# Performance work log

Measured on AMD Instinct MI355X. Metric: run time of the kernel, lower is better.

## Reference

```python
"""Hybrid streaming-encoder block: parallel head groups (Hymba-style) mixing a Mamba-2 SSD group
and a stick-breaking attention group, sandwich RMSNorm, dense SwiGLU channel mixer.

Inputs:  x (BATCH, SEQ, D_MODEL) float32 plus per-layer parameters stacked on a leading DEPTH axis.
Output:  (BATCH, SEQ, D_MODEL).
"""
import math
import jax, jax.numpy as jnp
from jax import lax
import numpy as np

D_MODEL = 1024
BATCH = 8
SEQ = 2048
DEPTH = 1

CHUNK = 64
Q_BLOCK = 128

SSD_HEADS = 8
SSD_HEAD_DIM = 64
D_SSD = SSD_HEADS * SSD_HEAD_DIM
SSD_GROUPS = 2
SSD_STATE = 128
CONV_WIDTH = 4
D_CONV = D_SSD + 2 * SSD_GROUPS * SSD_STATE

SB_HEADS = 8
SB_HEAD_DIM = 64
D_SB = SB_HEADS * SB_HEAD_DIM

D_MIX = D_SSD + D_SB
D_IN_PROJ = D_SSD + D_CONV + SSD_HEADS + 3 * D_SB

D_FF = int(math.ceil(8 * D_MODEL / 3 / 256) * 256)
EPS = 1e-6


def rms_norm(x, g):
    xf = x.astype(jnp.float32)
    y = xf * lax.rsqrt(jnp.mean(xf * xf, axis=-1, keepdims=True) + EPS)
    return (y * g.astype(jnp.float32)).astype(x.dtype)


def causal_depthwise_conv(u, w, b):
    k = w.shape[0]
    out = lax.conv_general_dilated(
        u, w[:, None, :].astype(u.dtype), window_strides=(1,), padding=[(k - 1, 0)],
        dimension_numbers=("NWC", "WIO", "NWC"), feature_group_count=u.shape[-1])
    return out + b.astype(u.dtype)


def segsum(a):
    t = a.shape[-1]
    cs = jnp.cumsum(a, axis=-1)
    diff = cs[..., :, None] - cs[..., None, :]
    mask = jnp.tril(jnp.ones((t, t), dtype=bool))
    return jnp.where(mask, diff, -jnp.inf)


def ssd_scan(xs, dt, a, bm, cm):
    b_, seq, n_heads, p = xs.shape
    g, n = bm.shape[-2:]
    r = n_heads // g
    c = seq // CHUNK
    x = (xs * dt[..., None]).reshape(b_, c, CHUNK, g, r, p)
    adt = (dt * a).reshape(b_, c, CHUNK, g, r).transpose(0, 3, 4, 1, 2)
    bc = bm.reshape(b_, c, CHUNK, g, n)
    cc = cm.reshape(b_, c, CHUNK, g, n)
    a_cs = jnp.cumsum(adt, axis=-1)
    decay_in = jnp.exp(segsum(adt))
    cb = jnp.einsum("bclgn,bcsgn->bgcls", cc, bc)
    y_diag = jnp.einsum("bgcls,bgrcls,bcsgrp->bclgrp", cb, decay_in, x)
    decay_states = jnp.exp(a_cs[..., -1:] - a_cs)
    chunk_states = jnp.einsum("bclgn,bgrcl,bclgrp->bcgrpn", bc, decay_states, x)
    chunk_decay = jnp.exp(a_cs[..., -1])

    def step(state, inp):
        s_c, d_c = inp
        return state * d_c[..., None, None] + s_c, state

    init = jnp.zeros_like(chunk_states[:, 0])
    _, prev = lax.scan(step, init, (jnp.moveaxis(chunk_states, 1, 0), jnp.moveaxis(chunk_decay, -1, 0)))
    prev = jnp.moveaxis(prev, 0, 1)
    y_off = jnp.einsum("bclgn,bcgrpn,bgrcl->bclgrp", cc, prev, jnp.exp(a_cs))
    return (y_diag + y_off).reshape(b_, seq, n_heads, p)


def stick_breaking_attention(q, k, v):
    seq, d = q.shape[2], q.shape[3]
    scale = 1.0 / math.sqrt(d)
    outs = []
    for i in range(seq // Q_BLOCK):
        start = i * Q_BLOCK
        end = start + Q_BLOCK
        kb = k[:, :, :end]
        vb = v[:, :, :end]
        z = jnp.einsum("bhqd,bhkd->bhqk", q[:, :, start:end], kb).astype(jnp.float32) * scale
        t_idx = start + jnp.arange(Q_BLOCK)
        s_idx = jnp.arange(end)
        strict = s_idx[None, :] < t_idx[:, None]
        log_1mb = jnp.where(strict, jax.nn.log_sigmoid(-z), 0.0)
        after = lax.cumsum(log_1mb, axis=3, reverse=True) - log_1mb
        w = jnp.where(strict, jnp.exp(jax.nn.log_sigmoid(z) + after), 0.0)
        outs.append(jnp.einsum("bhqk,bhkd->bhqd", w.astype(vb.dtype), vb))
    return jnp.concatenate(outs, axis=2)


def setup_inputs(seed: int = 0) -> dict:
    key = jax.random.key(seed)
    ks = jax.random.split(key, 20)
    f32 = jnp.float32

    def gain(k, n):
        return 1.0 + 0.02 * jax.random.normal(k, (DEPTH, n), f32)

    x = jax.random.normal(ks[0], (BATCH, SEQ, D_MODEL), f32)
    w_in = jax.random.normal(ks[1], (DEPTH, D_MODEL, D_IN_PROJ), f32) * D_MODEL ** -0.5
    conv_w = jax.random.normal(ks[2], (DEPTH, CONV_WIDTH, D_CONV), f32) * CONV_WIDTH ** -0.5
    conv_b = 0.02 * jax.random.normal(ks[3], (DEPTH, D_CONV), f32)
    dt0 = jnp.exp(jax.random.uniform(ks[4], (DEPTH, SSD_HEADS), f32, math.log(1e-3), math.log(1e-1)))
    dt_bias = dt0 + jnp.log(-jnp.expm1(-dt0))
    a_log = jnp.log(jax.random.uniform(ks[5], (DEPTH, SSD_HEADS), f32, 1.0, 16.0))
    d_skip = 1.0 + 0.1 * jax.random.normal(ks[6], (DEPTH, SSD_HEADS), f32)
    w_out = jax.random.normal(ks[7], (DEPTH, D_MIX, D_MODEL), f32) * D_MIX ** -0.5
    w_gate = jax.random.normal(ks[8], (DEPTH, D_MODEL, D_FF), f32) * D_MODEL ** -0.5
    w_up = jax.random.normal(ks[9], (DEPTH, D_MODEL, D_FF), f32) * D_MODEL ** -0.5
    w_down = jax.random.normal(ks[10], (DEPTH, D_FF, D_MODEL), f32) * D_FF ** -0.5
    return {
        "x": x,
        "pre_mix_gain": gain(ks[11], D_MODEL),
        "w_in": w_in,
        "conv_w": conv_w,
        "conv_b": conv_b,
        "dt_bias": dt_bias,
        "a_log": a_log,
        "d_skip": d_skip,
        "ssd_norm_gain": gain(ks[12], D_SSD),
        "sb_norm_gain": gain(ks[13], D_SB),
        "w_out": w_out,
        "post_mix_gain": gain(ks[14], D_MODEL),
        "pre_ffn_gain": gain(ks[15], D_MODEL),
        "w_gate": w_gate,
        "w_up": w_up,
        "w_down": w_down,
        "post_ffn_gain": gain(ks[16], D_MODEL),
    }


def reference(x, pre_mix_gain, w_in, conv_w, conv_b, dt_bias, a_log, d_skip, ssd_norm_gain,
              sb_norm_gain, w_out, post_mix_gain, pre_ffn_gain, w_gate, w_up, w_down, post_ffn_gain):
    b_, seq, _ = x.shape
    splits = np.cumsum([D_SSD, D_CONV, SSD_HEADS, D_SB, D_SB]).tolist()
    for layer in range(DEPTH):
        h = rms_norm(x, pre_mix_gain[layer])
        proj = h @ w_in[layer]
        z, xbc, dt_raw, q, k, v = jnp.split(proj, splits, axis=-1)

        xbc = jax.nn.silu(causal_depthwise_conv(xbc, conv_w[layer], conv_b[layer]))
        xs, bm, cm = jnp.split(xbc, [D_SSD, D_SSD + SSD_GROUPS * SSD_STATE], axis=-1)
        xs = xs.astype(jnp.float32).reshape(b_, seq, SSD_HEADS, SSD_HEAD_DIM)
        bm = bm.astype(jnp.float32).reshape(b_, seq, SSD_GROUPS, SSD_STATE)
        cm = cm.astype(jnp.float32).reshape(b_, seq, SSD_GROUPS, SSD_STATE)
        dt = jax.nn.softplus(dt_raw.astype(jnp.float32) + dt_bias[layer].astype(jnp.float32))
        a = -jnp.exp(a_log[layer].astype(jnp.float32))
        y = ssd_scan(xs, dt, a, bm, cm) + d_skip[layer].astype(jnp.float32)[:, None] * xs
        y = y.reshape(b_, seq, D_SSD) * jax.nn.silu(z.astype(jnp.float32))
        y = rms_norm(y.reshape(b_, seq, SSD_GROUPS, D_SSD // SSD_GROUPS),
                     ssd_norm_gain[layer].reshape(SSD_GROUPS, D_SSD // SSD_GROUPS))
        y_ssd = y.reshape(b_, seq, D_SSD).astype(x.dtype)

        def heads(t):
            return t.reshape(b_, seq, SB_HEADS, SB_HEAD_DIM).transpose(0, 2, 1, 3)
        o = stick_breaking_attention(heads(q), heads(k), heads(v)).transpose(0, 2, 1, 3)
        o = rms_norm(o, sb_norm_gain[layer].reshape(SB_HEADS, SB_HEAD_DIM))
        y_sb = o.reshape(b_, seq, D_SB).astype(x.dtype)

        mix = jnp.concatenate([y_ssd, y_sb], axis=-1) @ w_out[layer]
        x = x + rms_norm(mix, post_mix_gain[layer])

        h = rms_norm(x, pre_ffn_gain[layer])
        f = (jax.nn.silu(h @ w_gate[layer]) * (h @ w_up[layer])) @ w_down[layer]
        x = x + rms_norm(f, post_ffn_gain[layer])
    return x
```

## Files before the change

### kernel.hip

```cpp
#define REPMASK 0
#include <hip/hip_runtime.h>
#include <hip/hip_cooperative_groups.h>
#include <cstdio>
#include <cstdint>
namespace cg = cooperative_groups;
#ifndef REPMASK
#define REPMASK 0
#endif

constexpr int NB = 8, SEQ = 2048, DM = 1024, M = NB * SEQ;
constexpr int DIN = 3080;
constexpr int N1 = 3072;
constexpr int PZ = 0, PX = 512, PQ = 1536, PK = 2048, PV = 2560;
constexpr int DFF = 2816, N3 = 2 * DFF;
constexpr int NH = 8, HD = 64, NST = 128, CH = 64, NCH = SEQ / CH;
constexpr float EPS = 1e-6f;
constexpr float LOG2E = 1.4426950408889634f;
constexpr float QSCALE = 0.125f * LOG2E;

constexpr size_t MiB = 1u << 20;
constexpr size_t WS_W1 = 0, WS_W2 = 6 * MiB, WS_W3 = 8 * MiB, WS_W4 = 19 * MiB;
constexpr size_t WS_DT = 25 * MiB;
constexpr size_t WS_CD = 25 * MiB + 512 * 1024;
constexpr size_t WS_H = 26 * MiB;
// ... 236 lines not shown
        const float tot = (P[row * 4 + 0] + P[row * 4 + 1]) + (P[row * 4 + 2] + P[row * 4 + 3]);
        __hip_atomic_store((unsigned*)xbuf + (size_t)(u.pm * BM + row) * 4 + u.pn, __builtin_bit_cast(unsigned, tot), __ATOMIC_RELAXED, __HIP_MEMORY_SCOPE_AGENT);
    }
    asm volatile("s_waitcnt vmcnt(0)" ::: "memory");
    if (lane == 0) __hip_atomic_fetch_add(cnt + 64 * u.pm, 1u, __ATOMIC_RELAXED, __HIP_MEMORY_SCOPE_AGENT);
    if (wid == 0) {
        unsigned sp = 0u;
        while ((unsigned)__builtin_amdgcn_readfirstlane(__hip_atomic_load(cnt + 64 * u.pm, __ATOMIC_RELAXED, __HIP_MEMORY_SCOPE_AGENT)) < 32u) { __builtin_amdgcn_s_sleep(2); if (++sp > (1u << 22)) break; }
        __builtin_amdgcn_fence(__ATOMIC_ACQUIRE, "agent");
    }
    asm volatile("s_waitcnt vmcnt(0) lgkmcnt(0)" ::: "memory"); __builtin_amdgcn_s_barrier(); asm volatile("" ::: "memory");
    if (lane < 32) {
        const unsigned* slot = (const unsigned*)xbuf + (size_t)(u.pm * BM + row) * 4; float q = 0.f;
#pragma unroll
        for (int t = 0; t < 4; ++t) q += __builtin_bit_cast(float, __hip_atomic_load(slot + t, __ATOMIC_RELAXED, __HIP_MEMORY_SCOPE_AGENT));
        S[row] = rsqrtf(q * (1.f / 1024.f) + 1e-6f);
    }
    asm volatile("s_waitcnt vmcnt(0) lgkmcnt(0)" ::: "memory"); __builtin_amdgcn_s_barrier(); asm volatile("" ::: "memory");
}
struct EpiRmsRes {
    static constexpr bool PERM = false, AFTER_DRAIN = true;
    const bf16_t* x1b; float* out; const float* gain; float* xbuf; unsigned* cnt;
    __device__ __forceinline__ void fused(f32x4 (&acc)[2][2][4][2], const Unit& u, int wr, int wc, int fr, int fq, PG8_LAS unsigned char* lds, int wid, int lane) const {
        typedef unsigned u32x2v __attribute__((ext_vector_type(2)));
        const PG8_LAS float* S = (const PG8_LAS float*)(lds + 4096);
        const int col0 = u.pn * BM + wc * 32 + 4 * fq;
        u32x2v pre[2][4][2][2];
#pragma unroll
        for (int ai = 0; ai < 2; ++ai)
#pragma unroll
            for (int m = 0; m < 4; ++m) { const size_t off = (size_t)(u.pm * BM + ai * HALF + wr * 64 + m * 16 + fr) * 1024 + col0;
#pragma unroll
                for (int bj = 0; bj < 2; ++bj)
#pragma unroll
                    for (int n = 0; n < 2; ++n) pre[ai][m][bj][n] = *(const u32x2v*)(x1b + off + bj * HALF + n * 16); }
        rms_exchange(acc, u, wr, wc, fr, fq, lds, wid, lane, xbuf, cnt);
        f32x4 gv[2][2];
#pragma unroll
        for (int bj = 0; bj < 2; ++bj)
#pragma unroll
            for (int n = 0; n < 2; ++n) gv[bj][n] = *(const f32x4*)(gain + col0 + bj * HALF + n * 16);
#pragma unroll
        for (int ai = 0; ai < 2; ++ai)
#pragma unroll
            for (int m = 0; m < 4; ++m) { const int r = ai * HALF + wr * 64 + m * 16 + fr; const float rs = S[r]; const size_t off = (size_t)(u.pm * BM + r) * 1024 + col0;
#pragma unroll
                for (int bj = 0; bj < 2; ++bj)
#pragma unroll
                    for (int n = 0; n < 2; ++n) { const u32x2v pv = pre[ai][m][bj][n];
                        const f32x4 bs = {__builtin_bit_cast(float, pv.x << 16), __builtin_bit_cast(float, pv.x & 0xffff0000u), __builtin_bit_cast(float, pv.y << 16), __builtin_bit_cast(float, pv.y & 0xffff0000u)};
                        *(f32x4*)(out + off + bj * HALF + n * 16) = bs + acc[ai][bj][m][n] * rs * gv[bj][n]; } }
    }
};
struct EpiRmsResRms {
    static constexpr bool PERM = false, AFTER_DRAIN = true;
    const float* x; bf16_t* x1b; bf16_t* h2; const float* g1; const float* g2; float* xbuf1; unsigned* cnt1; float* xbuf2; unsigned* cnt2;
    __device__ __forceinline__ void fused(f32x4 (&acc)[2][2][4][2], const Unit& u, int wr, int wc, int fr, int fq, PG8_LAS unsigned char* lds, int wid, int lane) const {
        typedef unsigned u32x2v __attribute__((ext_vector_type(2)));
        const PG8_LAS float* S = (const PG8_LAS float*)(lds + 4096);
        const int col0 = u.pn * BM + wc * 32 + 4 * fq;
        rms_exchange(acc, u, wr, wc, fr, fq, lds, wid, lane, xbuf1, cnt1);
        {
            f32x4 gv[2][2];
#pragma unroll
            for (int bj = 0; bj < 2; ++bj)
#pragma unroll
                for (int n = 0; n < 2; ++n) gv[bj][n] = *(const f32x4*)(g1 + col0 + bj * HALF + n * 16);
#pragma unroll
            for (int ai = 0; ai < 2; ++ai)
#pragma unroll
                for (int m = 0; m < 4; ++m) { const int r = ai * HALF + wr * 64 + m * 16 + fr; const float rs = S[r]; const size_t off = (size_t)(u.pm * BM + r) * 1024 + col0;
#pragma unroll
                    for (int bj = 0; bj < 2; ++bj)
#pragma unroll
                        for (int n = 0; n < 2; ++n) { const f32x4 bs = *(const f32x4*)(x + off + bj * HALF + n * 16); acc[ai][bj][m][n] = bs + acc[ai][bj][m][n] * rs * gv[bj][n]; }
                    asm volatile("" : "+v"(acc[ai][0][m][0]), "+v"(acc[ai][0][m][1]), "+v"(acc[ai][1][m][0]), "+v"(acc[ai][1][m][1]));
                    if (m & 1) asm volatile("" ::: "memory"); }
        }
        rms_exchange(acc, u, wr, wc, fr, fq, lds, wid, lane, xbuf2, cnt2);
        f32x4 gv[2][2];
#pragma unroll
        for (int bj = 0; bj < 2; ++bj)
#pragma unroll
            for (int n = 0; n < 2; ++n) gv[bj][n] = *(const f32x4*)(g2 + col0 + bj * HALF + n * 16);
#pragma unroll
        for (int ai = 0; ai < 2; ++ai)
#pragma unroll
            for (int m = 0; m < 4; ++m) { const int r = ai * HALF + wr * 64 + m * 16 + fr; const float rs = S[r]; const size_t off = (size_t)(u.pm * BM + r) * 1024 + col0;
#pragma unroll
                for (int bj = 0; bj < 2; ++bj)
#pragma unroll
                    for (int n = 0; n < 2; ++n) { const f32x4 x1 = acc[ai][bj][m][n]; { u32x2v xw; xw.x = cvt_pk_bf16(x1[0], x1[1]); xw.y = cvt_pk_bf16(x1[2], x1[3]); *(u32x2v*)(x1b + off + bj * HALF + n * 16) = xw; }
                        const f32x4 o = x1 * rs * gv[bj][n]; u32x2v w; w.x = cvt_pk_bf16(o[0], o[1]); w.y = cvt_pk_bf16(o[2], o[3]); *(u32x2v*)(h2 + off + bj * HALF + n * 16) = w; }
                asm volatile("" ::: "memory"); }
    }
};
struct EpiF32 {
    static constexpr bool PERM = true, AFTER_DRAIN = false;
    float* O; int ldc;
    __device__ __forceinline__ void operator()(const f32x4 (&acc)[2][2][4][2], const Unit& u, int wr, int wc, int fr, int fq) const {
        const int row0 = u.pm * BM + wr * 64 + fr, col0 = u.pn * BM + wc * 32 + 8 * fq;
#pragma unroll
        for (int ai = 0; ai < 2; ++ai)
#pragma unroll
            for (int m = 0; m < 4; ++m) { float* rowp = O + (size_t)(row0 + ai * HALF + m * 16) * ldc + col0;
#pragma unroll
                for (int bj = 0; bj < 2; ++bj) { *(f32x4*)(rowp + bj * HALF) = acc[ai][bj][m][0]; *(f32x4*)(rowp + bj * HALF + 4) = acc[ai][bj][m][1]; } }
    }
};
struct EpiSwiglu {
    static constexpr bool PERM = true, AFTER_DRAIN = false;
    bf16_t* O;
    __device__ __forceinline__ void operator()(const f32x4 (&acc)[2][2][4][2], const Unit& u, int wr, int wc, int fr, int fq) const {
        const int row0 = u.pm * BM + wr * 64 + fr, col0 = u.pn * HALF + wc * 32 + 8 * fq;
        const __amdgpu_buffer_rsrc_t rs = wt_rsrc(O, 96u << 20);
        const unsigned bshift = (unsigned)(u.pm >> 3) << 20;
#pragma unroll
        for (int ai = 0; ai < 2; ++ai)
#pragma unroll
            for (int m = 0; m < 4; ++m) { const unsigned rowb = (unsigned)(((size_t)(row0 + ai * HALF + m * 16) * DFF + col0) * 2) + bshift;
                float r[8];
#pragma unroll
                for (int n = 0; n < 2; ++n)
#pragma unroll
                    for (int e = 0; e < 4; ++e) { const float g = acc[ai][0][m][n][e], up = acc[ai][1][m][n][e];
                        r[4 * n + e] = g * __builtin_amdgcn_rcpf(1.f + __expf(-g)) * up; }
                u32x4 w; w.x = cvt_pk_bf16(r[0], r[1]); w.y = cvt_pk_bf16(r[2], r[3]); w.z = cvt_pk_bf16(r[4], r[5]); w.w = cvt_pk_bf16(r[6], r[7]);
                wt16(rs, rowb, w); }
    }
};
}

struct Args {
    const float* x; const float* pre_mix_gain; const float* w_in; const float* conv_w; const float* conv_b; const float* dt_bias; const float* a_log; const float* d_skip;
    const float* ssd_norm_gain; const float* sb_norm_gain; const float* w_out; const float* post_mix_gain; const float* pre_ffn_gain; const float* w_gate; const float* w_up;
    const float* w_down; const float* post_ffn_gain; float* out; unsigned char* ws; int ph_lo, ph_hi;
};

__device__ __forceinline__ void transpose_item(const float* src, int ldw, bf16* dst, int K, LAS float* scr, int lane, __amdgpu_buffer_rsrc_t wr, const bf16* wbase) {
    float tv[32];
#pragma unroll
    for (int i = 0; i < 32; ++i) tv[i] = src[(size_t)(2 * i + (lane >> 5)) * ldw + (lane & 31)];
#pragma unroll
    for (int i = 0; i < 32; ++i) scr[(2 * i + (lane >> 5)) * 33 + (lane & 31)] = tv[i];
    asm volatile("s_waitcnt lgkmcnt(0)" ::: "memory");
    const int c = lane & 7;
#pragma unroll
    for (int j = 0; j < 4; ++j) { const int n = (lane >> 3) + 8 * j; const LAS float* s = scr + (8 * c) * 33 + n;
        v4u o; o.x = pk2(s[0 * 33], s[1 * 33]); o.y = pk2(s[2 * 33], s[3 * 33]); o.z = pk2(s[4 * 33], s[5 * 33]); o.w = pk2(s[6 * 33], s[7 * 33]);
        wt16(wr, (unsigned)((dst + (size_t)n * K + 8 * c - wbase) * 2), o); }
    asm volatile("s_waitcnt lgkmcnt(0)" ::: "memory");
}

__device__ __forceinline__ void phase_p0(const Args& a, LAS unsigned char* lds, bool defer_w4) {
    const int tid = threadIdx.x, lane = tid & 63, wave = tid >> 6;
    const int gw = blockIdx.x * NWAVES + wave, NGW = gridDim.x * NWAVES;
    unsigned char* ws = a.ws;
    LAS float* scr = (LAS float*)(lds + wave * 8704);
    LAS float* wdt = (LAS float*)(lds + 73728);
    for (int i = tid; i < 8192; i += NTHR) { const int hd = i & 7, k = i >> 3; wdt[hd * 1024 + k] = a.w_in[(size_t)k * DIN + 1536 + hd]; }
    __syncthreads();
    bf16* W1 = (bf16*)(ws + WS_W1); bf16* W2 = (bf16*)(ws + WS_W2); bf16* W3 = (bf16*)(ws + WS_W3); bf16* W4 = (bf16*)(ws + WS_W4);
    const __amdgpu_buffer_rsrc_t wrs = wt_rsrc(W1, 25u << 20);
    constexpr int I1 = 16 * 48, I2 = 16 * 32, I3 = 16 * 88, I4 = 44 * 32;
    const int NITEMS = 2 * I1 + I2 + 2 * I3 + (defer_w4 ? 0 : I4);
    for (int _rp = 0; _rp < 1 + (((REPMASK) >> 12) & 1); ++_rp)
    for (int it = gw; it < NITEMS; it += NGW) {
        int r = it;
        if (r < I1) { const int kb = r / 48, nb = r % 48; transpose_item(a.w_in + (size_t)(64 * kb) * DIN + 32 * nb, DIN, W1 + (size_t)(32 * nb) * 1024 + 64 * kb, 1024, scr, lane, wrs, W1); continue; } r -= I1;
        if (r < I1) { const int kb = r / 48, nb = r % 48; transpose_item(a.w_in + (size_t)(64 * kb) * DIN + 1544 + 32 * nb, DIN, W1 + (size_t)(1536 + 32 * nb) * 1024 + 64 * kb, 1024, scr, lane, wrs, W1); continue; } r -= I1;
        if (r < I2) { const int kb = r / 32, nb = r % 32; transpose_item(a.w_out + (size_t)(64 * kb) * 1024 + 32 * nb, 1024, W2 + (size_t)(32 * nb) * 1024 + 64 * kb, 1024, scr, lane, wrs, W1); continue; } r -= I2;
        if (r < I3) { const int kb = r / 88, nb = r % 88, n0 = 32 * nb; transpose_item(a.w_gate + (size_t)(64 * kb) * DFF + n0, DFF, W3 + (size_t)(256 * (n0 >> 7) + (n0 & 127)) * 1024 + 64 * kb, 1024, scr, lane, wrs, W1); continue; } r -= I3;
        if (r < I3) { const int kb = r / 88, nb = r % 88, n0 = 32 * nb; transpose_item(a.w_up + (size_t)(64 * kb) * DFF + n0, DFF, W3 + (size_t)(256 * (n0 >> 7) + 128 + (n0 & 127)) * 1024 + 64 * kb, 1024, scr, lane, wrs, W1); continue; } r -= I3;
        { const int kb = r / 32, nb = r % 32; transpose_item(a.w_down + (size_t)(64 * kb) * 1024 + 32 * nb, 1024, W4 + (size_t)(32 * nb) * DFF + 64 * kb, DFF, scr, lane, wrs, W1); }
    }
    bf16* H = (bf16*)(ws + WS_H); float* DT = (float*)(ws + WS_DT);
    const int hh = lane >> 5, b4 = (lane >> 4) & 1, b3 = (lane >> 3) & 1;
    v4f gpm[4];
#pragma unroll
    for (int j = 0; j < 4; ++j) gpm[j] = ((const v4f*)a.pre_mix_gain)[lane + 64 * j];
    v4f v[4], vn[4];
    if (gw < M) {
#pragma unroll
        for (int j = 0; j < 4; ++j) v[j] = ((const v4f*)(a.x + (size_t)gw * DM))[lane + 64 * j];
    }
    for (int _rq = 0; _rq < 1 + (((REPMASK) >> 13) & 1); ++_rq)
    for (int m = gw; m < M; m += NGW) {
        const int mn = m + NGW < M ? m + NGW : gw;
        if (true) {
#pragma unroll
            for (int j = 0; j < 4; ++j) vn[j] = ((const v4f*)(a.x + (size_t)mn * DM))[lane + 64 * j];
        }
        float s = 0.f;
#pragma unroll
        for (int j = 0; j < 4; ++j) s += (v[j].x * v[j].x + v[j].y * v[j].y) + (v[j].z * v[j].z + v[j].w * v[j].w);
        const float rstd = rsqrtf(wave_sum(s) * (1.f / DM) + EPS);
        float da[8];
#pragma unroll
        for (int hd = 0; hd < 8; ++hd) da[hd] = 0.f;
        unsigned long long* o8 = (unsigned long long*)(H + (size_t)m * DM) + lane;
#pragma unroll
        for (int j = 0; j < 4; ++j) {
            const v4f hv = v[j] * rstd * gpm[j];
            wt8(o8 + 64 * j, pk2(hv.x, hv.y), pk2(hv.z, hv.w));
#pragma unroll
            for (int hd = 0; hd < 8; ++hd) { const v4f w = *(const LAS v4f*)(wdt + hd * 1024 + 4 * lane + 256 * j); da[hd] += (hv.x * w.x + hv.y * w.y) + (hv.z * w.z + hv.w * w.w); }
        }
        float k4[4], k2[2], k1;
#pragma unroll
        for (int i = 0; i < 4; ++i) { const float keep = hh ? da[4 + i] : da[i], send = hh ? da[i] : da[4 + i]; k4[i] = keep + __shfl_xor(send, 32); }
#pragma unroll
        for (int i = 0; i < 2; ++i) { const float keep = b4 ? k4[2 + i] : k4[i], send = b4 ? k4[i] : k4[2 + i]; k2[i] = keep + __shfl_xor(send, 16); }
        { const float keep = b3 ? k2[1] : k2[0], send = b3 ? k2[0] : k2[1]; k1 = keep + __shfl_xor(send, 8); }
        k1 += __shfl_xor(k1, 4); k1 += __shfl_xor(k1, 2); k1 += __shfl_xor(k1, 1);
        if ((lane & 7) == 0) DT[(size_t)m * 8 + (lane >> 3)] = k1;
#pragma unroll
        for (int j = 0; j < 4; ++j) v[j] = vn[j];
    }
}

__device__ __forceinline__ void phase_w4(const Args& a, LAS unsigned char* lds) {
    if (blockIdx.x < 128) return;
    const int lane = threadIdx.x & 63, wave = threadIdx.x >> 6, gw = (blockIdx.x - 128) * NWAVES + wave, NGW = 128 * NWAVES;
    LAS float* scr = (LAS float*)(lds + wave * 8704);
    bf16* W1 = (bf16*)(a.ws + WS_W1); bf16* W4 = (bf16*)(a.ws + WS_W4);
    const __amdgpu_buffer_rsrc_t wrs = wt_rsrc(W1, 25u << 20);
    for (int r = gw; r < 44 * 32; r += NGW) { const int kb = r / 32, nb = r % 32; transpose_item(a.w_down + (size_t)(64 * kb) * 1024 + 32 * nb, 1024, W4 + (size_t)(32 * nb) * DFF + 64 * kb, DFF, scr, lane, wrs, W1); }
}

__device__ __forceinline__ void phase_conv_naive(const Args& a) {
    const bf16* PROJ = (const bf16*)(a.ws + WS_PROJ); float* XC = (float*)(a.ws + WS_CS);
    const size_t total = (size_t)M * 1024, stride = (size_t)gridDim.x * NTHR;
    for (size_t idx = (size_t)blockIdx.x * NTHR + threadIdx.x; idx < total; idx += stride) {
        const int m = (int)(idx >> 10), ch = (int)(idx & 1023), t = m & (SEQ - 1);
        float acc = a.conv_b[ch];
#pragma unroll
        for (int j = 0; j < 4; ++j) { const int tt = t - 3 + j; if (tt >= 0) acc += a.conv_w[j * 1024 + ch] * bf2f(PROJ[(size_t)(m - 3 + j) * N1 + PX + ch]); }
        XC[idx] = siluf(acc);
    }
}

__device__ __forceinline__ void phase_ssd_naive(const Args& a, LAS unsigned char* lds) {
    if (blockIdx.x >= 16) return;
    const int tid = threadIdx.x, lane = tid & 63, wave = tid >> 6;
    const int b = blockIdx.x >> 1, g = blockIdx.x & 1;
    const bool act = tid < 256;
    const int hl = (tid >> 6) & 3, p = tid & 63, h = 4 * g + hl;
    const bf16* PROJ = (const bf16*)(a.ws + WS_PROJ); const float* XC = (const float*)(a.ws + WS_CS); const float* DT = (const float*)(a.ws + WS_DT);
    bf16* YC = (bf16*)(a.ws + WS_H);
    LAS float* sBC = (LAS float*)lds; LAS float* red = (LAS float*)(lds + 1024);
    float st[128];
#pragma unroll
    for (int n = 0; n < 128; ++n) st[n] = 0.f;
    const float av = -__expf(a.a_log[h]), dtb = a.dt_bias[h], dsk = a.d_skip[h], gain = a.ssd_norm_gain[g * 256 + hl * 64 + p];
    for (int t = 0; t < SEQ; ++t) {
        const size_t m = (size_t)b * SEQ + t;
        if (act) sBC[tid] = XC[m * 1024 + (tid < 128 ? 512 + g * 128 + tid : 768 + g * 128 + (tid - 128))];
        __syncthreads();
        float y = 0.f;
        if (act) {
            const float dt = softplusf(DT[m * 8 + h] + dtb), dA = __expf(dt * av), xv = XC[m * 1024 + h * 64 + p], dx = dt * xv;
#pragma unroll
            for (int n = 0; n < 128; ++n) { st[n] = st[n] * dA + dx * sBC[n]; y += sBC[128 + n] * st[n]; }
            y += dsk * xv;
            y *= siluf(bf2f(PROJ[m * N1 + PZ + h * 64 + p]));
        }
        const float ss = wave_sum(y * y);
        if (lane == 0) red[wave] = ss;
        __syncthreads();
        const float tot = (red[0] + red[1]) + (red[2] + red[3]);
        if (act) YC[m * 1024 + h * 64 + p] = (bf16)f2bf(y * rsqrtf(tot * (1.f / 256.f) + EPS) * gain);
    }
}

__device__ __forceinline__ void phase_attn_naive(const Args& a, LAS unsigned char* lds) {
    const int tid = threadIdx.x;
    const bf16* PROJ = (const bf16*)(a.ws + WS_PROJ); bf16* YC = (bf16*)(a.ws + WS_H);
    LAS float* sK = (LAS float*)(lds + 4096); LAS float* sV = (LAS float*)(lds + 4096 + 16384);
    for (int unit = blockIdx.x; unit < 256; unit += gridDim.x) {
        const int b = unit >> 5, h = (unit >> 2) & 7, qb = unit & 3;
        const int t = qb * 512 + tid; const size_t m = (size_t)b * SEQ + t;
        float q[64], o[64];
#pragma unroll
        for (int d = 0; d < 64; ++d) { q[d] = bf2f(PROJ[m * N1 + PQ + h * 64 + d]); o[d] = 0.f; }
        float P = 1.f;
        for (int kt = qb * 8 + 7; kt >= 0; --kt) {
            __syncthreads();
#pragma unroll
            for (int i = 0; i < 8; ++i) { const int idx = tid + 512 * i, key = idx >> 6, d = idx & 63; const size_t mk = (size_t)b * SEQ + kt * 64 + key;
                sK[idx] = bf2f(PROJ[mk * N1 + PK + h * 64 + d]); sV[idx] = bf2f(PROJ[mk * N1 + PV + h * 64 + d]); }
            __syncthreads();
            for (int kk = 63; kk >= 0; --kk) {
                const int s = kt * 64 + kk;
                if (s < t) {
                    float z = 0.f;
#pragma unroll
                    for (int d = 0; d < 64; ++d) z += q[d] * sK[kk * 64 + d];
                    z = fminf(z, 100.f);
                    const float e = exp2f(z), r = 1.f / (1.f + e);
                    P *= r;
                    const float w = e * P;
#pragma unroll
                    for (int d = 0; d < 64; ++d) o[d] += w * sV[kk * 64 + d];
                }
            }
        }
        float ss = 0.f;
#pragma unroll
        for (int d = 0; d < 64; ++d) ss += o[d] * o[d];
        const float rstd = rsqrtf(ss * (1.f / 64.f) + EPS);
#pragma unroll
        for (int d = 0; d < 64; ++d) YC[m * 1024 + 512 + h * 64 + d] = (bf16)f2bf(o[d] * rstd * a.sb_norm_gain[h * 64 + d]);
    }
}


typedef short v4i16 __attribute__((ext_vector_type(4)));
typedef short bf16x8v __attribute__((ext_vector_type(8)));
constexpr int AT_KSTR = 144, AT_KBYTES = 64 * AT_KSTR, AT_VBYTES = 64 * 128, AT_BUF = AT_KBYTES + AT_VBYTES;
#define MFMA32(a, b, c) __builtin_amdgcn_mfma_f32_32x32x16_bf16((a), (b), (c), 0, 0, 0)

template <bool DIAG>
__device__ __forceinline__ void attn_tile(LAS const unsigned char* Kb, LAS const unsigned char* Vb, const bf16x8v (&qf)[4], f32x16& o0, f32x16& o1, float& carry,
                                          int qrel, int l32, int hh, unsigned vbase0, unsigned vbase1) {
    f32x16 p[2];
    bf16x8v kf[2][4];
#pragma unroll
    for (int blk = 0; blk < 2; ++blk)
#pragma unroll
        for (int s = 0; s < 4; ++s) kf[blk][s] = *(LAS const bf16x8v*)(Kb + (32 * blk + l32) * AT_KSTR + 32 * s + 16 * hh);
    asm volatile("s_waitcnt lgkmcnt(0)" ::: "memory");
#pragma unroll
    for (int bi = 0; bi < 2; ++bi) {
        const int blk = 1 - bi;
#pragma unroll
        for (int i = 0; i < 16; ++i) p[blk][i] = 0.f;
#pragma unroll
        for (int s = 0; s < 4; ++s) p[blk] = MFMA32(kf[blk][s], qf[s], p[blk]);
    }
#pragma unroll
    for (int bi = 0; bi < 2; ++bi) {
        const int blk = 1 - bi;
        float R[16];
#pragma unroll
        for (int i = 0; i < 16; ++i) {
            float rv = __builtin_amdgcn_rcpf(1.f + __builtin_amdgcn_exp2f(p[blk][i]));
            if (DIAG) { const int krel = 32 * blk + (i & 3) + 8 * (i >> 2) + 4 * hh; if (krel >= qrel) rv = 1.f; }
            R[i] = rv;
        }
        float GG[4], sel[4];
#pragma unroll
        for (int g = 0; g < 4; ++g) { R[4 * g + 2] *= R[4 * g + 3]; R[4 * g + 1] *= R[4 * g + 2]; R[4 * g] *= R[4 * g + 1]; }
#pragma unroll
        for (int g = 0; g < 4; g += 2) {
            const unsigned ua = __builtin_bit_cast(unsigned, R[4 * g]), ub = __builtin_bit_cast(unsigned, R[4 * g + 4]);
            auto s1 = __builtin_amdgcn_permlane32_swap(ua, ub, false, false);
            auto s2 = __builtin_amdgcn_permlane32_swap(ub, ua, false, false);
            const float pa = __builtin_bit_cast(float, hh ? s2[0] : s1[1]), pb2 = __builtin_bit_cast(float, hh ? s1[0] : s2[1]);
            GG[g] = R[4 * g] * pa; GG[g + 1] = R[4 * g + 4] * pb2;
            sel[g] = hh ? 1.f : pa; sel[g + 1] = hh ? 1.f : pb2;
        }
        float T3 = carry, T2 = T3 * GG[3], T1 = T2 * GG[2], T0 = T1 * GG[1];
        carry = T0 * GG[0];
        const float base[4] = {T0 * sel[0], T1 * sel[1], T2 * sel[2], T3 * sel[3]};
        float w[16];
#pragma unroll
        for (int g = 0; g < 4; ++g) {
            w[4 * g + 3] = base[g] * (1.f - R[4 * g + 3]); w[4 * g + 2] = base[g] * (R[4 * g + 3] - R[4 * g + 2]);
            w[4 * g + 1] = base[g] * (R[4 * g + 2] - R[4 * g + 1]); w[4 * g] = base[g] * (R[4 * g + 1] - R[4 * g]);
        }
#pragma unroll
        for (int s = 0; s < 2; ++s) {
            v4u pk; pk.x = cvtpk(w[8 * s], w[8 * s + 1]); pk.y = cvtpk(w[8 * s + 2], w[8 * s + 3]); pk.z = cvtpk(w[8 * s + 4], w[8 * s + 5]); pk.w = cvtpk(w[8 * s + 6], w[8 * s + 7]);
            const bf16x8v pb = __builtin_bit_cast(bf16x8v, pk);
            const int rowoff = (32 * blk + 16 * s) * 128;
            const v4i16 a0l = __builtin_amdgcn_ds_read_tr16_b64_v4i16((LAS v4i16*)(Vb + vbase0 + rowoff));
            const v4i16 a0h = __builtin_amdgcn_ds_read_tr16_b64_v4i16((LAS v4i16*)(Vb + vbase0 + rowoff + 8 * 128));
            const v4i16 a1l = __builtin_amdgcn_ds_read_tr16_b64_v4i16((LAS v4i16*)(Vb + vbase1 + rowoff));
            const v4i16 a1h = __builtin_amdgcn_ds_read_tr16_b64_v4i16((LAS v4i16*)(Vb + vbase1 + rowoff + 8 * 128));
            const bf16x8v va0 = __builtin_shufflevector(a0l, a0h, 0, 1, 2, 3, 4, 5, 6, 7), va1 = __builtin_shufflevector(a1l, a1h, 0, 1, 2, 3, 4, 5, 6, 7);
// ... 359 lines not shown
        for (int j = 0; j < 4; ++j) { v[j] = (v4f){bflo(mv[j].x), bfhi(mv[j].x), bflo(mv[j].y), bfhi(mv[j].y)}; s += (v[j].x * v[j].x + v[j].y * v[j].y) + (v[j].z * v[j].z + v[j].w * v[j].w); }
        const float rstd = rsqrtf(wave_sum(s) * (1.f / DM) + EPS);
        float s2 = 0.f;
#pragma unroll
        for (int j = 0; j < 4; ++j) { xv[j] = xv[j] + v[j] * rstd * g1[j]; orow[64 * j] = xv[j];
            s2 += (xv[j].x * xv[j].x + xv[j].y * xv[j].y) + (xv[j].z * xv[j].z + xv[j].w * xv[j].w); }
        const float rstd2 = rsqrtf(wave_sum(s2) * (1.f / DM) + EPS);
        unsigned long long* o8 = (unsigned long long*)(H + (size_t)m * DM) + lane;
#pragma unroll
        for (int j = 0; j < 4; ++j) { const v4f hv = xv[j] * rstd2 * g2[j];
            o8[64 * j] = (unsigned long long)pk2(hv.x, hv.y) | ((unsigned long long)pk2(hv.z, hv.w) << 32); }
#pragma unroll
        for (int j = 0; j < 4; ++j) { mv[j] = mvn[j]; xv[j] = xvn[j]; }
    }
}
__device__ __forceinline__ void phase_norm2(const Args& a) {
    const int lane = threadIdx.x & 63, wave = threadIdx.x >> 6, gw = blockIdx.x * NWAVES + wave, NGW = gridDim.x * NWAVES;
    const bf16* F = (const bf16*)(a.ws + WS_CS);
    v4f g1[4];
#pragma unroll
    for (int j = 0; j < 4; ++j) g1[j] = ((const v4f*)a.post_ffn_gain)[lane + 64 * j];
    v2u fv[4], fvn[4]; v4f xv[4], xvn[4];
    if (gw < M) {
#pragma unroll
        for (int j = 0; j < 4; ++j) { fv[j] = ((const v2u*)(F + (size_t)gw * DM))[lane + 64 * j]; xv[j] = ((const v4f*)(a.out + (size_t)gw * DM))[lane + 64 * j]; }
    }
    for (int m = gw; m < M; m += NGW) {
        const int mn = m + NGW;
        if (mn < M) {
#pragma unroll
            for (int j = 0; j < 4; ++j) { fvn[j] = ((const v2u*)(F + (size_t)mn * DM))[lane + 64 * j]; xvn[j] = ((const v4f*)(a.out + (size_t)mn * DM))[lane + 64 * j]; }
        }
        v4f* orow = (v4f*)(a.out + (size_t)m * DM) + lane;
        v4f v[4]; float s = 0.f;
#pragma unroll
        for (int j = 0; j < 4; ++j) { v[j] = (v4f){bflo(fv[j].x), bfhi(fv[j].x), bflo(fv[j].y), bfhi(fv[j].y)}; s += (v[j].x * v[j].x + v[j].y * v[j].y) + (v[j].z * v[j].z + v[j].w * v[j].w); }
        const float rstd = rsqrtf(wave_sum(s) * (1.f / DM) + EPS);
#pragma unroll
        for (int j = 0; j < 4; ++j) orow[64 * j] = xv[j] + v[j] * rstd * g1[j];
#pragma unroll
        for (int j = 0; j < 4; ++j) { fv[j] = fvn[j]; xv[j] = xvn[j]; }
    }
}

#define XB_TMO      128
#define XB_XCNT(j)  (256  + 64 * (j))
#define XB_XSUB(j)  (1280 + 64 * (j))
#define XB_XGEN(j)  (2304 + 64 * (j))
#define XB_TOP      3328
#define XB_TOPGEN   3392
#define XCD_BAR_WORDS 3456
#define XB_SPIN_CAP (1u << 18)

__device__ __forceinline__ unsigned xb_ld(unsigned* p)              { return __hip_atomic_load(p, __ATOMIC_RELAXED, __HIP_MEMORY_SCOPE_AGENT); }
__device__ __forceinline__ unsigned xb_add(unsigned* p, unsigned v) { return __hip_atomic_fetch_add(p, v, __ATOMIC_RELAXED, __HIP_MEMORY_SCOPE_AGENT); }
__device__ __forceinline__ unsigned xb_xcc_id() { return (unsigned)__builtin_amdgcn_s_getreg((3 << 11) | 20) & 0xFu; }
#define XB_SPIN(cond, bar) do { unsigned _sp = 0; while (cond) { __builtin_amdgcn_s_sleep(1); \
    if ((++_sp & 255u) == 0u) { if (xb_ld(&(bar)[XB_TMO])) break; if (_sp > XB_SPIN_CAP) { atomicAdd(&(bar)[XB_TMO], 1u); break; } } } } while (0)

struct XcdBarrier {
    unsigned* bar; unsigned x;
    volatile LAS unsigned* st;
};

__device__ __forceinline__ XcdBarrier xcd_barrier_post(unsigned* bar, volatile LAS unsigned* st) {
    XcdBarrier b; b.bar = bar; b.x = xb_xcc_id(); b.st = st;
    if (threadIdx.x == 0) (void)xb_add(&bar[XB_XCNT(b.x)], 1u);
    return b;
}
__device__ __forceinline__ void xcd_barrier_complete(unsigned* bar, unsigned x, unsigned& nloc, unsigned& nx) {
    const unsigned G = gridDim.x * gridDim.y * gridDim.z;
    unsigned sum, cnt, mine, sp = 0u;
    for (;;) {
        sum = 0u; cnt = 0u; mine = 0u;
#pragma unroll
        for (unsigned j = 0; j < 16; ++j) { const unsigned c = xb_ld(&bar[XB_XCNT(j)]); sum += c; cnt += (c > 0u) ? 1u : 0u; mine = (j == x) ? c : mine; }
        if (sum == G) break;
        __builtin_amdgcn_s_sleep(1);
        if ((++sp & 255u) == 0u) { if (xb_ld(&bar[XB_TMO])) break; if (sp > XB_SPIN_CAP) { atomicAdd(&bar[XB_TMO], 1u); break; } }
    }
    nloc = mine > 0u ? mine : 1u; nx = cnt > 0u ? cnt : 1u;
}

__device__ __forceinline__ void xcd_barrier(const XcdBarrier& b) {
    asm volatile("s_waitcnt vmcnt(0)" ::: "memory");
    __syncthreads();
    if (threadIdx.x == 0) {
        unsigned* bar = b.bar;
        __builtin_amdgcn_s_waitcnt(0);
        unsigned nloc = b.st[0], nx = b.st[1];
        if (nloc == 0u) { xcd_barrier_complete(bar, b.x, nloc, nx); b.st[0] = nloc; b.st[1] = nx; }
        const unsigned old = xb_add(&bar[XB_XSUB(b.x)], 1u);
        const unsigned gen = old / nloc;
        if (old + 1u == (gen + 1u) * nloc) {
            __builtin_amdgcn_fence(__ATOMIC_RELEASE, "agent");
            asm volatile("s_waitcnt vmcnt(0)" ::: "memory");
            const unsigned og = xb_add(&bar[XB_TOP], 1u);
            const unsigned tg = og / nx;
            if (og + 1u == (tg + 1u) * nx) xb_add(&bar[XB_TOPGEN], 1u);
            else XB_SPIN(xb_ld(&bar[XB_TOPGEN]) == tg, bar);
            __builtin_amdgcn_fence(__ATOMIC_ACQUIRE, "agent");
            xb_add(&bar[XB_XGEN(b.x)], 1u);
            asm volatile("s_waitcnt vmcnt(0)" ::: "memory");
        } else {
            XB_SPIN(xb_ld(&bar[XB_XGEN(b.x)]) == gen, bar);
            __builtin_amdgcn_fence(__ATOMIC_ACQUIRE, "agent");
            asm volatile("s_waitcnt vmcnt(0)" ::: "memory");
        }
    }
    __syncthreads();
}


__device__ __forceinline__ int ssd_item(int item) {
    if (gridDim.x != 256) return item;
    const int blk = item & 255, k = item >> 8, grp = blk & 7, j = blk >> 3;
    return (grp << 6) | (j + 32 * k);
}
#define XL_SUB(g) (3472 + 16 * (g))
#define XL_GEN(g) (3600 + 16 * (g))
#define XL_MASK(g) (3456 + (g))
__device__ __forceinline__ void local_barrier(unsigned* ctl, int g) {
    asm volatile("s_waitcnt vmcnt(0)" ::: "memory");
    __syncthreads();
    if (threadIdx.x == 0) {
        const unsigned old = xb_add(&ctl[XL_SUB(g)], 1u), gen = old / 32u;
        if (old + 1u == (gen + 1u) * 32u) xb_add(&ctl[XL_GEN(g)], 1u);
        else { unsigned sp = 0u; while (xb_ld(&ctl[XL_GEN(g)]) == gen) { __builtin_amdgcn_s_sleep(1); if (++sp > (1u << 22)) break; } }
        __builtin_amdgcn_fence(__ATOMIC_ACQUIRE, "agent");
        asm volatile("s_waitcnt vmcnt(0)" ::: "memory");
    }
    __syncthreads();
}
constexpr int NPHASE = 10;
__global__ void __launch_bounds__(NTHR, 2) fwd(Args a) {
    extern __shared__ __attribute__((aligned(16))) unsigned char lds_raw[];
    LAS unsigned char* lds = (LAS unsigned char*)lds_raw;
    const int lo = a.ph_lo, hi = a.ph_hi;
#ifndef REPMASK
#define REPMASK 0
#endif
#define REP(k) for (int _r = 0; _r < (((REPMASK) >> (k)) & 1) + 1; ++_r)
#define IN(k) (lo <= (k) && (k) < hi)
#define SEAM(k) do { if (IN(k) && IN((k) + 1)) xcd_barrier(bar); } while (0)
    unsigned char* ws = a.ws;
    volatile LAS unsigned* misc = (volatile LAS unsigned*)(lds + 131072);
    if (threadIdx.x < 2) misc[threadIdx.x] = 0u;
    __syncthreads();
    XcdBarrier bar = xcd_barrier_post((unsigned*)(ws + WS_CTL), misc);
    unsigned* ctlw = (unsigned*)(ws + WS_CTL);
    if (threadIdx.x == 0) __hip_atomic_fetch_or(&ctlw[XL_MASK(blockIdx.x & 7)], 1u << bar.x, __ATOMIC_RELAXED, __HIP_MEMORY_SCOPE_AGENT);
    if ((REPMASK) & 16384) { for (int i = 0; i < 10; ++i) xcd_barrier(bar); }
    const bool defer_w4 = (gridDim.x == 256) && lo == 0 && hi > 7;
    if (IN(0)) REP(0) { phase_p0(a, lds, defer_w4); __syncthreads(); }
    SEAM(0);
    bool colo = false;
    if ((gridDim.x == 256) && lo == 0 && hi > 5) {
        unsigned seen = 0u; colo = true;
#pragma unroll
        for (int g8 = 0; g8 < 8; ++g8) { const unsigned mk = xb_ld(&ctlw[XL_MASK(g8)]); colo = colo && mk != 0u && (mk & (mk - 1u)) == 0u && (seen & mk) == 0u; seen |= mk; }
        colo = __builtin_amdgcn_readfirstlane(colo ? 1 : 0) != 0;
    }
#define SEAM_L(k) do { if (IN(k) && IN((k) + 1)) { if (colo) local_barrier(ctlw, blockIdx.x & 7); else xcd_barrier(bar); } } while (0)
    if (IN(1)) REP(1) { pg8::Gemm g{(const bf16*)(ws + WS_H), (const bf16*)(ws + WS_W1), M, N1, DM}; pg8::StaticOrder S; S.init(M, N1, gridDim.x, blockIdx.x);
        pg8::EpiProj E{(bf16*)(ws + WS_PROJ)}; pg8::gemm_phase<pg8::EpiProj, pg8::StaticOrder, true, true>(lds, g, S, E); }
    SEAM_L(1);
    const bool att_first = colo && (blockIdx.x & 1) && IN(2) && IN(4);
    if (att_first) { phase_attn(a, lds); __syncthreads(); }
    if (IN(2)) REP(2) { phase_ssd_s1(a, lds); }
    SEAM_L(2);
    if (IN(3)) REP(3) { phase_ssd_s2(a); }
    SEAM_L(3);
    if (IN(4)) { REP(10) { phase_ssd_s3(a, lds); __syncthreads(); } if (!att_first) REP(11) { phase_attn(a, lds); __syncthreads(); } }
    SEAM_L(4);
    const bool fuse_n1 = (gridDim.x == 256) && lo <= 5 && hi > 7;
    if (IN(5)) { pg8::Gemm g{(const bf16*)(ws + WS_H), (const bf16*)(ws + WS_W2), M, DM, DM}; pg8::StaticOrder S; S.init(M, DM, gridDim.x, blockIdx.x);
        if (fuse_n1) {
            pg8::EpiRmsResRms E{a.x, (bf16*)(ws + WS_CS), (bf16*)(ws + WS_PB), a.post_mix_gain, a.pre_ffn_gain, (float*)(ws + WS_CTL + 65536 + 262144), (unsigned*)(ws + WS_CTL + 32768), (float*)(ws + WS_CTL + 65536 + 524288), (unsigned*)(ws + WS_CTL + 49152)};
            pg8::gemm_phase<pg8::EpiRmsResRms, pg8::StaticOrder, false, true>(lds, g, S, E);
        } else {
            pg8::EpiBf16 E{(bf16*)(ws + WS_PROJ), DM}; pg8::gemm_phase<pg8::EpiBf16, pg8::StaticOrder, true, true>(lds, g, S, E);
        }
    }
    if (!fuse_n1) {
    SEAM(5);
    if (IN(6)) REP(6) { phase_norm1(a); }
    }
    SEAM_L(6);
    if (IN(7)) REP(7) { pg8::Gemm g{(const bf16*)(ws + (fuse_n1 ? WS_PB : WS_H)), (const bf16*)(ws + WS_W3), M, N3, DM}; pg8::StaticOrder S; S.init(M, N3, gridDim.x, blockIdx.x);
        pg8::EpiSwiglu E{(bf16*)(ws + WS_PROJ)}; pg8::gemm_phase<pg8::EpiSwiglu, pg8::StaticOrder, true, true>(lds, g, S, E);
        if (defer_w4) { __syncthreads(); phase_w4(a, lds); } }
    SEAM(7);
    if (IN(8)) { pg8::Gemm g{(const bf16*)(ws + WS_PROJ), (const bf16*)(ws + WS_W4), M, DM, DFF, (size_t)1 << 20}; pg8::StaticOrder S; S.init(M, DM, gridDim.x, blockIdx.x);
        if (gridDim.x == 256 && hi > 9 && lo <= 5) {
            pg8::EpiRmsRes E{(const bf16*)(ws + WS_CS), a.out, a.post_ffn_gain, (float*)(ws + WS_CTL + 65536), (unsigned*)(ws + WS_CTL + 16384)};
            pg8::gemm_phase<pg8::EpiRmsRes, pg8::StaticOrder, false, true>(lds, g, S, E);
        } else {
            pg8::EpiBf16 E{(bf16*)(ws + WS_CS), DM}; pg8::gemm_phase<pg8::EpiBf16, pg8::StaticOrder, true, true>(lds, g, S, E);
            SEAM(8);
            if (IN(9)) { phase_norm2(a); }
        }
    }
#undef IN
#undef SEAM
}

#ifndef N_LAUNCHES
#define N_LAUNCHES 1
#endif
extern "C" void kernel_launch(void* const* d_in, const int* in_sizes, int n_in, void* d_out, int out_size, void* d_ws, size_t ws_size, hipStream_t stream) {
    static int grid = 0;
    if (grid == 0) {
        if (n_in != 17 || out_size != M * DM || ws_size < WS_END) { fprintf(stderr, "kernel_launch: unexpected problem (n_in %d out %d ws %zu)\n", n_in, out_size, ws_size); grid = -1; return; }
        int dev = 0, cus = 0, per_cu = 0;
        hipGetDevice(&dev); hipDeviceGetAttribute(&cus, hipDeviceAttributeMultiprocessorCount, dev);
        if (hipFuncSetAttribute((const void*)fwd, hipFuncAttributeMaxDynamicSharedMemorySize, LDS_BYTES) != hipSuccess) { fprintf(stderr, "kernel_launch: hipFuncSetAttribute failed\n"); grid = -1; return; }
        if (hipOccupancyMaxActiveBlocksPerMultiprocessor(&per_cu, (const void*)fwd, NTHR, LDS_BYTES) != hipSuccess || per_cu < 1) { fprintf(stderr, "kernel_launch: occupancy query says %d blocks per CU\n", per_cu); per_cu = 1; }
        (void)hipGetLastError();
        grid = cus;
    }
    if (grid < 0) return;
    if (hipMemsetAsync((char*)d_ws + WS_CTL, 0, 65536, stream) != hipSuccess) { fprintf(stderr, "kernel_launch: memset failed\n"); return; }
    Args a{};
    const float** ap = (const float**)&a;
    for (int i = 0; i < 17; ++i) ap[i] = (const float*)d_in[i];
    a.out = (float*)d_out; a.ws = (unsigned char*)d_ws;
#if N_LAUNCHES == 1
    a.ph_lo = 0; a.ph_hi = NPHASE;
    void* args[] = {&a};
    hipError_t e = hipLaunchCooperativeKernel((const void*)fwd, dim3(grid), dim3(NTHR), args, LDS_BYTES, stream);
    if (e != hipSuccess) fprintf(stderr, "cooperative launch failed: %s (grid %d)\n", hipGetErrorString(e), grid);
#else
    for (int ph = 0; ph < NPHASE; ++ph) { a.ph_lo = ph; a.ph_hi = ph + 1; hipLaunchKernelGGL(fwd, dim3(grid), dim3(NTHR), LDS_BYTES, stream, a); }
#endif
}
```

Before: 538.4 us.

## Defer W2/W3 weight transposes out of prologue, overlapping with the first projection GEMM

The prologue now only transposes the in-projection weights (W1). The out-projection and gate/up weight transposes move into a new phase that runs around the first GEMM: even blocks do it before the GEMM and odd blocks after it. A global atomic counter plus a spin-wait before the out-projection GEMM makes sure all transposes have finished. The aim is to shorten the serial prologue by hiding transpose traffic behind GEMM and SSD/attention work, at the cost of extra contention during phase 1 and a spin that gives up after a bounded count.

```diff
diff --git a/kernel.hip b/kernel.hip
--- a/kernel.hip
+++ b/kernel.hip
@@ -412,7 +412,7 @@
     asm volatile("s_waitcnt lgkmcnt(0)" ::: "memory");
 }
 
-__device__ __forceinline__ void phase_p0(const Args& a, LAS unsigned char* lds, bool defer_w4) {
+__device__ __forceinline__ void phase_p0(const Args& a, LAS unsigned char* lds, bool defer_w4, bool defer_w23) {
     const int tid = threadIdx.x, lane = tid & 63, wave = tid >> 6;
     const int gw = blockIdx.x * NWAVES + wave, NGW = gridDim.x * NWAVES;
     unsigned char* ws = a.ws;
@@ -423,7 +423,8 @@
     bf16* W1 = (bf16*)(ws + WS_W1); bf16* W2 = (bf16*)(ws + WS_W2); bf16* W3 = (bf16*)(ws + WS_W3); bf16* W4 = (bf16*)(ws + WS_W4);
     const __amdgpu_buffer_rsrc_t wrs = wt_rsrc(W1, 25u << 20);
     constexpr int I1 = 16 * 48, I2 = 16 * 32, I3 = 16 * 88, I4 = 44 * 32;
-    const int NITEMS = 2 * I1 + I2 + 2 * I3 + (defer_w4 ? 0 : I4);
+    const int NITEMS = defer_w23 ? 2 * I1 : 2 * I1 + I2 + 2 * I3 + (defer_w4 ? 0 : I4);
+    (void)0;
     for (int _rp = 0; _rp < 1 + (((REPMASK) >> 12) & 1); ++_rp)
     for (int it = gw; it < NITEMS; it += NGW) {
         int r = it;
@@ -486,6 +487,22 @@
     bf16* W1 = (bf16*)(a.ws + WS_W1); bf16* W4 = (bf16*)(a.ws + WS_W4);
     const __amdgpu_buffer_rsrc_t wrs = wt_rsrc(W1, 25u << 20);
     for (int r = gw; r < 44 * 32; r += NGW) { const int kb = r / 32, nb = r % 32; transpose_item(a.w_down + (size_t)(64 * kb) * 1024 + 32 * nb, 1024, W4 + (size_t)(32 * nb) * DFF + 64 * kb, DFF, scr, lane, wrs, W1); }
+}
+
+__device__ __forceinline__ void phase_w23(const Args& a, LAS unsigned char* lds) {
+    const int lane = threadIdx.x & 63, wave = threadIdx.x >> 6, gw = blockIdx.x * NWAVES + wave, NGW = gridDim.x * NWAVES;
+    LAS float* scr = (LAS float*)(lds + wave * 8704);
+    bf16* W1 = (bf16*)(a.ws + WS_W1); bf16* W2 = (bf16*)(a.ws + WS_W2); bf16* W3 = (bf16*)(a.ws + WS_W3);
+    const __amdgpu_buffer_rsrc_t wrs = wt_rsrc(W1, 25u << 20);
+    constexpr int I2 = 16 * 32, I3 = 16 * 88;
+    for (int it = gw; it < I2 + 2 * I3; it += NGW) {
+        int r = it;
+        if (r < I2) { const int kb = r / 32, nb = r % 32; transpose_item(a.w_out + (size_t)(64 * kb) * 1024 + 32 * nb, 1024, W2 + (size_t)(32 * nb) * 1024 + 64 * kb, 1024, scr, lane, wrs, W1); continue; } r -= I2;
+        if (r < I3) { const int kb = r / 88, nb = r % 88, n0 = 32 * nb; transpose_item(a.w_gate + (size_t)(64 * kb) * DFF + n0, DFF, W3 + (size_t)(256 * (n0 >> 7) + (n0 & 127)) * 1024 + 64 * kb, 1024, scr, lane, wrs, W1); continue; } r -= I3;
+        { const int kb = r / 88, nb = r % 88, n0 = 32 * nb; transpose_item(a.w_up + (size_t)(64 * kb) * DFF + n0, DFF, W3 + (size_t)(256 * (n0 >> 7) + 128 + (n0 & 127)) * 1024 + 64 * kb, 1024, scr, lane, wrs, W1); }
+    }
+    asm volatile("s_waitcnt vmcnt(0)" ::: "memory");
+    if (lane == 0) __hip_atomic_fetch_add((unsigned*)(a.ws + WS_CTL) + 3744, 1u, __ATOMIC_RELAXED, __HIP_MEMORY_SCOPE_AGENT);
 }
 
 __device__ __forceinline__ void phase_conv_naive(const Args& a) {
@@ -1151,7 +1168,8 @@
     if (threadIdx.x == 0) __hip_atomic_fetch_or(&ctlw[XL_MASK(blockIdx.x & 7)], 1u << bar.x, __ATOMIC_RELAXED, __HIP_MEMORY_SCOPE_AGENT);
     if ((REPMASK) & 16384) { for (int i = 0; i < 10; ++i) xcd_barrier(bar); }
     const bool defer_w4 = (gridDim.x == 256) && lo == 0 && hi > 7;
-    if (IN(0)) REP(0) { phase_p0(a, lds, defer_w4); __syncthreads(); }
+    const bool defer_w23 = defer_w4;
+    if (IN(0)) REP(0) { phase_p0(a, lds, defer_w4, defer_w23); __syncthreads(); }
     SEAM(0);
     bool colo = false;
     if ((gridDim.x == 256) && lo == 0 && hi > 5) {
@@ -1161,8 +1179,10 @@
         colo = __builtin_amdgcn_readfirstlane(colo ? 1 : 0) != 0;
     }
 #define SEAM_L(k) do { if (IN(k) && IN((k) + 1)) { if (colo) local_barrier(ctlw, blockIdx.x & 7); else xcd_barrier(bar); } } while (0)
+    if (defer_w23 && IN(1) && !(blockIdx.x & 1)) { phase_w23(a, lds); __syncthreads(); }
     if (IN(1)) REP(1) { pg8::Gemm g{(const bf16*)(ws + WS_H), (const bf16*)(ws + WS_W1), M, N1, DM}; pg8::StaticOrder S; S.init(M, N1, gridDim.x, blockIdx.x);
         pg8::EpiProj E{(bf16*)(ws + WS_PROJ)}; pg8::gemm_phase<pg8::EpiProj, pg8::StaticOrder, true, true>(lds, g, S, E); }
+    if (defer_w23 && IN(1) && (blockIdx.x & 1)) { __syncthreads(); phase_w23(a, lds); __syncthreads(); }
     SEAM_L(1);
     const bool att_first = colo && (blockIdx.x & 1) && IN(2) && IN(4);
     if (att_first) { phase_attn(a, lds); __syncthreads(); }
@@ -1172,6 +1192,11 @@
     SEAM_L(3);
     if (IN(4)) { REP(10) { phase_ssd_s3(a, lds); __syncthreads(); } if (!att_first) REP(11) { phase_attn(a, lds); __syncthreads(); } }
     SEAM_L(4);
+    if (defer_w23 && IN(5)) {
+        if (threadIdx.x == 0) { unsigned sp = 0u; while (xb_ld(&ctlw[3744]) < (unsigned)(gridDim.x * NWAVES)) { __builtin_amdgcn_s_sleep(2); if (++sp > (1u << 22)) break; }
+            __builtin_amdgcn_fence(__ATOMIC_ACQUIRE, "agent"); asm volatile("s_waitcnt vmcnt(0)" ::: "memory"); }
+        __syncthreads();
+    }
     const bool fuse_n1 = (gridDim.x == 256) && lo <= 5 && hi > 7;
     if (IN(5)) { pg8::Gemm g{(const bf16*)(ws + WS_H), (const bf16*)(ws + WS_W2), M, DM, DM}; pg8::StaticOrder S; S.init(M, DM, gridDim.x, blockIdx.x);
         if (fuse_n1) {
```

After: 537.8 us. About the same (-0.1%).
